# Optimization experiments

Hardware: AMD Instinct MI355X
Metric: run time of the kernel (lower is better)

## Reference

```python
"""One inference step of a hybrid diffusion / flow-matching backbone (4 interleaved layers).

Layer i uses token mixer (i mod 2): 0 = differential attention, 1 = multi-head latent attention.
Each layer is one gated mixer sub-layer with sandwich RMSNorm and adaLN modulation.

Inputs:
  x_prompt      (BATCH, SEQ, D_MODEL)            context tokens of new requests (group i)
  x_sample      (DEC_BATCH, DEC_SEQ, D_MODEL)    noisy latent grid tokens (group ii)
  cache_diff_k  (DEC_BATCH, N_DIFF, PAST_LEN, DA_HEADS, 2, DA_DH)  context keys, diff-attn layers
  cache_diff_v  (DEC_BATCH, N_DIFF, PAST_LEN, DA_HEADS, DA_DV)     context values, diff-attn layers
  cache_mla_ckv (DEC_BATCH, N_MLA, PAST_LEN, MLA_KV_LORA)          compressed context KV latents
  cache_mla_kpe (DEC_BATCH, N_MLA, PAST_LEN, MLA_ROPE)             decoupled context keys (no position)
  c             (DEC_BATCH, D_MODEL)  conditioning of latent requests
  c_ctx         (D_MODEL,)            learned constant conditioning of context tokens
  then weights (layer-stacked).
Output tuple:
  (y_prompt (BATCH, SEQ, D_MODEL), y_sample (DEC_BATCH, DEC_SEQ, D_MODEL),
   state_diff_k (BATCH, N_DIFF, SEQ, DA_HEADS, 2, DA_DH), state_diff_v (BATCH, N_DIFF, SEQ, DA_HEADS, DA_DV),
   state_mla_ckv (BATCH, N_MLA, SEQ, MLA_KV_LORA), state_mla_kpe (BATCH, N_MLA, SEQ, MLA_ROPE))
with N_DIFF = ceil(DEPTH/2), N_MLA = floor(DEPTH/2).
"""
import math
import jax, jax.numpy as jnp
from jax import lax

D_MODEL = 1024
BATCH = 16
SEQ = 256
DEPTH = 4
DEC_BATCH = 4
DEC_SEQ = 1024
PAST_LEN = 256

GRID_W = 64
N_MIXERS = 2
MIX_WIDTH = D_MODEL
DA_HEADS = 8
DA_DH = 64
DA_DV = 2 * DA_DH
DA_IN = 2 * DA_HEADS * 2 * DA_DH + DA_HEADS * DA_DV + MIX_WIDTH
MLA_HEADS = 8
MLA_Q_LORA = 384
MLA_KV_LORA = 256
MLA_NOPE = 128
MLA_ROPE = 64
MLA_DV = 128
MLA_IN = MLA_Q_LORA + MLA_KV_LORA + MLA_ROPE + MIX_WIDTH
ROPE_THETA = 10000.0
NORM_EPS = 1e-6
Q_BLOCK = 128


F32 = jnp.float32


def rmsnorm(x, g):
    xf = x.astype(F32)
    y = xf * lax.rsqrt(jnp.mean(xf * xf, axis=-1, keepdims=True) + NORM_EPS)
    return (y * g.astype(F32)).astype(x.dtype)


def axial_rope(n_tokens, dim):
    rows = n_tokens // GRID_W
    row = jnp.repeat(jnp.arange(rows), GRID_W).astype(F32)
    col = jnp.tile(jnp.arange(GRID_W), rows).astype(F32)
    n_freq = dim // 4
    inv = ROPE_THETA ** (-jnp.arange(n_freq, dtype=F32) / n_freq)
    ang = jnp.concatenate([row[:, None] * inv, col[:, None] * inv], axis=-1)
    return jnp.cos(ang), jnp.sin(ang)


def apply_rope(x, cos, sin):
    shape = (cos.shape[0],) + (1,) * (x.ndim - 3) + (cos.shape[-1],)
    cos = cos.reshape(shape)
    sin = sin.reshape(shape)
    xf = x.astype(F32)
    half = x.shape[-1] // 2
    x1, x2 = xf[..., :half], xf[..., half:]
    out = jnp.concatenate([x1 * cos - x2 * sin, x1 * sin + x2 * cos], axis=-1)
    return out.astype(x.dtype)


def ada_mod(cond, w, b):
    m = jax.nn.silu(cond) @ w + b
    if m.ndim == 2:
        m = m[:, None, :]
    shift, scale, gate = jnp.split(m, 3, axis=-1)
    return shift, scale, gate


def map_query_blocks(fn, q):
    b, s = q.shape[0], q.shape[1]
    if s % Q_BLOCK != 0 or s <= Q_BLOCK:
        return fn(q)
    nb = s // Q_BLOCK
    qb = jnp.swapaxes(q.reshape((b, nb, Q_BLOCK) + q.shape[2:]), 0, 1)
    out = jnp.swapaxes(lax.map(fn, qb), 0, 1)
    return out.reshape((b, s) + out.shape[3:])


def diff_project(h, w_in):
    b, s = h.shape[:2]
    proj = h @ w_in
    nq = DA_HEADS * 2 * DA_DH
    q, k, v, gate = jnp.split(proj, [nq, 2 * nq, 2 * nq + DA_HEADS * DA_DV], axis=-1)
    q = q.reshape(b, s, DA_HEADS, 2, DA_DH)
    k = k.reshape(b, s, DA_HEADS, 2, DA_DH)
    v = v.reshape(b, s, DA_HEADS, DA_DV)
    return q, k, v, gate


def diff_attend(q, k, v, gate, lam, lam_init, g_sub):
    scale = DA_DH ** -0.5

    def block(qb):
        s = jnp.einsum('bqhcd,bkhcd->bhcqk', qb, k, preferred_element_type=F32) * scale
        p = jax.nn.softmax(s, axis=-1)
        w = p[:, :, 0] - lam * p[:, :, 1]
        return jnp.einsum('bhqk,bkhe->bqhe', w.astype(v.dtype), v)

    o = map_query_blocks(block, q)
    o = rmsnorm(o, g_sub) * (1.0 - lam_init)
    b, sq = o.shape[:2]
    return o.reshape(b, sq, MIX_WIDTH) * jax.nn.silu(gate)


def mla_project(h, w_in, g_qa, w_qb, g_kva):
    b, s = h.shape[:2]
    proj = h @ w_in
    q_a, kv_a, k_pe, gate = jnp.split(
        proj, [MLA_Q_LORA, MLA_Q_LORA + MLA_KV_LORA, MLA_Q_LORA + MLA_KV_LORA + MLA_ROPE], axis=-1)
    q = (rmsnorm(q_a, g_qa) @ w_qb).reshape(b, s, MLA_HEADS, MLA_NOPE + MLA_ROPE)
    c_kv = rmsnorm(kv_a, g_kva)
    return q, c_kv, k_pe, gate


def mla_rope(q, k_pe, cos, sin):
    q_pe = apply_rope(q[..., MLA_NOPE:], cos, sin)
    q = jnp.concatenate([q[..., :MLA_NOPE], q_pe], axis=-1)
    return q, apply_rope(k_pe, cos, sin)


def mla_attend(q, c_kv, k_pe, gate, w_kvb):
    b, sk = c_kv.shape[:2]
    kv = (c_kv @ w_kvb).reshape(b, sk, MLA_HEADS, MLA_NOPE + MLA_DV)
    k_nope, v = kv[..., :MLA_NOPE], kv[..., MLA_NOPE:]
    k = jnp.concatenate(
        [k_nope, jnp.broadcast_to(k_pe[:, :, None, :], (b, sk, MLA_HEADS, MLA_ROPE))], axis=-1)
    scale = (MLA_NOPE + MLA_ROPE) ** -0.5

    def block(qb):
        s = jnp.einsum('bqhd,bkhd->bhqk', qb, k, preferred_element_type=F32) * scale
        p = jax.nn.softmax(s, axis=-1)
        return jnp.einsum('bhqk,bkhe->bqhe', p.astype(v.dtype), v)

    o = map_query_blocks(block, q)
    sq = o.shape[1]
    return o.reshape(b, sq, MIX_WIDTH) * jax.nn.silu(gate)


def setup_inputs(seed: int = 0) -> dict:
    key = jax.random.key(seed)
    ks = iter(jax.random.split(key, 32))
    n_diff = (DEPTH + 1) // 2
    n_mla = DEPTH // 2

    def nrm(shape, scale=1.0):
        return jax.random.normal(next(ks), shape, F32) * scale

    def gain(shape):
        return 1.0 + nrm(shape, 0.05)

    return {
        'x_prompt': nrm((BATCH, SEQ, D_MODEL)),
        'x_sample': nrm((DEC_BATCH, DEC_SEQ, D_MODEL)),
        'cache_diff_k': nrm((DEC_BATCH, n_diff, PAST_LEN, DA_HEADS, 2, DA_DH)),
        'cache_diff_v': nrm((DEC_BATCH, n_diff, PAST_LEN, DA_HEADS, DA_DV)),
        'cache_mla_ckv': nrm((DEC_BATCH, n_mla, PAST_LEN, MLA_KV_LORA)),
        'cache_mla_kpe': nrm((DEC_BATCH, n_mla, PAST_LEN, MLA_ROPE)),
        'c': nrm((DEC_BATCH, D_MODEL)),
        'c_ctx': nrm((D_MODEL,)),
        'w_ada': nrm((DEPTH, D_MODEL, 3 * D_MODEL), 0.5 * D_MODEL ** -0.5),
        'b_ada': nrm((DEPTH, 3 * D_MODEL), 0.01),
        'g_pre': gain((DEPTH, D_MODEL)),
        'g_post': gain((DEPTH, D_MODEL)),
        'w_out': nrm((DEPTH, MIX_WIDTH, D_MODEL), MIX_WIDTH ** -0.5),
        'da_w_in': nrm((n_diff, D_MODEL, DA_IN), D_MODEL ** -0.5),
        'da_lam_q1': nrm((n_diff, DA_DH), 0.1),
        'da_lam_k1': nrm((n_diff, DA_DH), 0.1),
        'da_lam_q2': nrm((n_diff, DA_DH), 0.1),
        'da_lam_k2': nrm((n_diff, DA_DH), 0.1),
        'da_g_sub': gain((n_diff, DA_DV)),
        'mla_w_in': nrm((n_mla, D_MODEL, MLA_IN), D_MODEL ** -0.5),
        'mla_g_qa': gain((n_mla, MLA_Q_LORA)),
        'mla_w_qb': nrm((n_mla, MLA_Q_LORA, MLA_HEADS * (MLA_NOPE + MLA_ROPE)), MLA_Q_LORA ** -0.5),
        'mla_g_kva': gain((n_mla, MLA_KV_LORA)),
        'mla_w_kvb': nrm((n_mla, MLA_KV_LORA, MLA_HEADS * (MLA_NOPE + MLA_DV)), MLA_KV_LORA ** -0.5),
    }


def reference(x_prompt, x_sample, cache_diff_k, cache_diff_v, cache_mla_ckv, cache_mla_kpe,
              c, c_ctx, w_ada, b_ada, g_pre, g_post, w_out,
              da_w_in, da_lam_q1, da_lam_k1, da_lam_q2, da_lam_k2, da_g_sub,
              mla_w_in, mla_g_qa, mla_w_qb, mla_g_kva, mla_w_kvb):
    x_ctx = x_prompt
    x_lat = x_sample
    s_lat = x_lat.shape[1]
    rope_da = axial_rope(s_lat, DA_DH)
    rope_mla = axial_rope(s_lat, MLA_ROPE)
    st_dk, st_dv, st_ckv, st_kpe = [], [], [], []

    for i in range(DEPTH):
        j = i // N_MIXERS
        kind = i % N_MIXERS
        sh_c, sc_c, gt_c = ada_mod(c_ctx, w_ada[i], b_ada[i])
        sh_l, sc_l, gt_l = ada_mod(c, w_ada[i], b_ada[i])
        hc = rmsnorm(x_ctx, g_pre[i]) * (1.0 + sc_c) + sh_c
        hl = rmsnorm(x_lat, g_pre[i]) * (1.0 + sc_l) + sh_l

        if kind == 0:
            lam_init = 0.8 - 0.6 * math.exp(-0.3 * i)
            lam = (jnp.exp(jnp.sum(da_lam_q1[j].astype(F32) * da_lam_k1[j].astype(F32)))
                   - jnp.exp(jnp.sum(da_lam_q2[j].astype(F32) * da_lam_k2[j].astype(F32)))
                   + lam_init)
            qc, kc, vc, gc = diff_project(hc, da_w_in[j])
            st_dk.append(kc)
            st_dv.append(vc)
            oc = diff_attend(qc, kc, vc, gc, lam, lam_init, da_g_sub[j])
            ql, kl, vl, gl = diff_project(hl, da_w_in[j])
            ql = apply_rope(ql, *rope_da)
            kl = apply_rope(kl, *rope_da)
            kl = jnp.concatenate([kl, cache_diff_k[:, j]], axis=1)
            vl = jnp.concatenate([vl, cache_diff_v[:, j]], axis=1)
            ol = diff_attend(ql, kl, vl, gl, lam, lam_init, da_g_sub[j])
        else:
            qc, ckv_c, kpe_c, gc = mla_project(hc, mla_w_in[j], mla_g_qa[j], mla_w_qb[j], mla_g_kva[j])
            st_ckv.append(ckv_c)
            st_kpe.append(kpe_c)
            oc = mla_attend(qc, ckv_c, kpe_c, gc, mla_w_kvb[j])
            ql, ckv_l, kpe_l, gl = mla_project(hl, mla_w_in[j], mla_g_qa[j], mla_w_qb[j], mla_g_kva[j])
            ql, kpe_l = mla_rope(ql, kpe_l, *rope_mla)
            ckv_all = jnp.concatenate([ckv_l, cache_mla_ckv[:, j]], axis=1)
            kpe_all = jnp.concatenate([kpe_l, cache_mla_kpe[:, j]], axis=1)
            ol = mla_attend(ql, ckv_all, kpe_all, gl, mla_w_kvb[j])

        x_ctx = x_ctx + gt_c * rmsnorm(oc @ w_out[i], g_post[i])
        x_lat = x_lat + gt_l * rmsnorm(ol @ w_out[i], g_post[i])

    state_diff_k = jnp.stack(st_dk, axis=1)
    state_diff_v = jnp.stack(st_dv, axis=1)
    state_mla_ckv = jnp.stack(st_ckv, axis=1)
    state_mla_kpe = jnp.stack(st_kpe, axis=1)
    return (x_ctx, x_lat, state_diff_k, state_diff_v, state_mla_ckv, state_mla_kpe)
```

## Files before the change

### kernel.hip

```cpp
#include <hip/hip_runtime.h>
#include <hip/hip_cooperative_groups.h>
#include <cstdio>
namespace cg = cooperative_groups;

#ifndef MULTI_LAUNCH
#define MULTI_LAUNCH 0
#endif

typedef unsigned short u16;
typedef __attribute__((ext_vector_type(8))) short bf16x8;
typedef __attribute__((ext_vector_type(4))) float f32x4;
typedef __attribute__((ext_vector_type(4))) unsigned u32x4;
typedef __attribute__((ext_vector_type(2))) unsigned u32x2;

#define DEVI __device__ __forceinline__

struct Params {
  const float* in[24];
  float* out;
  unsigned char* ws;
  int ph_lo, ph_hi;
};

constexpr size_t MBy = 1u << 20;
constexpr size_t WS_WOUT = 0;
constexpr size_t WS_WDAIN = 8 * MBy;
constexpr size_t WS_WMLAIN = 24 * MBy;
constexpr size_t WS_WQB = 31 * MBy;
constexpr size_t WS_WKVB = 34 * MBy;
constexpr size_t WS_WKVBG = 36 * MBy;
constexpr size_t WS_ADA = 38 * MBy;
constexpr size_t WS_ROPE = 39 * MBy;
constexpr size_t WS_MISC = 40 * MBy;
constexpr size_t WS_H = 41 * MBy;
constexpr size_t WS_O = WS_H;
constexpr size_t WS_Q = 57 * MBy;
constexpr size_t WS_T = WS_Q;
constexpr size_t WS_CTXK = 81 * MBy;
constexpr size_t WS_KDLAT = 93 * MBy;
constexpr size_t WS_VTCTX = 113 * MBy;
constexpr size_t WS_VTLATD = 121 * MBy;
constexpr size_t WS_VTLATM = 141 * MBy;
constexpr size_t WS_G = 151 * MBy;
constexpr size_t WS_QA = 167 * MBy;
constexpr size_t WS_CKVA = 173 * MBy;
constexpr size_t WS_SSQQ = 183 * MBy;
constexpr size_t WS_SSQKV = 184 * MBy;
constexpr size_t WS_KMLAT = 185 * MBy;
constexpr size_t WS_KVRAW = 215 * MBy;
constexpr size_t KDLAT_J = (size_t)4 * 1280 * 1024;
constexpr size_t VTLATD_J = (size_t)4 * 8 * 128 * 1280;
constexpr size_t CKVA_J = (size_t)9216 * 256;
constexpr size_t KMLAT_J = (size_t)4 * 8 * 1280 * 192;

constexpr size_t OUT_Y = 0;
constexpr size_t OUT_SK = 8388608;
constexpr size_t OUT_SV = 16777216;
constexpr size_t OUT_CKV = 25165824;
constexpr size_t OUT_KPE = 27262976;

constexpr float EPS = 1e-6f;
constexpr float LOG2E = 1.4426950408889634f;

enum { I_XP = 0, I_XS, I_CDK, I_CDV, I_CCKV, I_CKPE, I_C, I_CCTX, I_WADA, I_BADA, I_GPRE, I_GPOST, I_WOUT,
       I_DAWIN, I_LQ1, I_LK1, I_LQ2, I_LK2, I_GSUB, I_MWIN, I_GQA, I_WQB, I_GKVA, I_WKVB };

DEVI int tidx() { int t = threadIdx.x; asm volatile("" : "+v"(t)); return t; }
DEVI u16 f2bf(float f) {
  unsigned u = __float_as_uint(f);
  u += 0x7fffu + ((u >> 16) & 1u);
  return (u16)(u >> 16);
}
typedef __attribute__((ext_vector_type(2))) float f32x2_t;
typedef __attribute__((ext_vector_type(2))) __bf16 bf16x2_t;
DEVI unsigned pk2(float a, float b) {
  f32x2_t v = {a, b};
  bf16x2_t r = __builtin_convertvector(v, bf16x2_t);
  return __builtin_bit_cast(unsigned, r);
}
DEVI float bf2f(unsigned v) { return __uint_as_float(v << 16); }
DEVI void st_bf4(u16* p, f32x4 v) {
  uint2 u; u.x = pk2(v[0], v[1]); u.y = pk2(v[2], v[3]);
  *(uint2*)p = u;
}
DEVI void st_pair(u16* p, int g, f32x4 a, f32x4 b) {
  const bool odd = g & 1;
  f32x4 send, recv;
#pragma unroll
  for (int i = 0; i < 4; ++i) send[i] = odd ? a[i] : b[i];
#pragma unroll
  for (int i = 0; i < 4; ++i) recv[i] = __shfl_xor(send[i], 16, 64);
  f32x4 lo, hi;
#pragma unroll
  for (int i = 0; i < 4; ++i) { lo[i] = odd ? recv[i] : a[i]; hi[i] = odd ? b[i] : recv[i]; }
  u32x4 u;
  u[0] = pk2(lo[0], lo[1]); u[1] = pk2(lo[2], lo[3]); u[2] = pk2(hi[0], hi[1]); u[3] = pk2(hi[2], hi[3]);
  *(u32x4*)(p + (odd ? 16 : 0) + (g >> 1) * 8) = u;
}
DEVI void st_f4(float* p, f32x4 v) { *(float4*)p = make_float4(v[0], v[1], v[2], v[3]); }
DEVI f32x4 mfma16(bf16x8 a, bf16x8 b, f32x4 c) { return __builtin_amdgcn_mfma_f32_16x16x32_bf16(a, b, c, 0, 0, 0); }
DEVI float silu(float x) { return x * __builtin_amdgcn_rcpf(1.f + __builtin_amdgcn_exp2f(-1.4426950408889634f * x)); }
DEVI float xshfl(float v, int m) { return __shfl_xor(v, m, 64); }

DEVI void rope4(f32x4& x1, f32x4& x2, const float* cs, const float* sn) {
  float4 c = *(const float4*)cs; float4 s = *(const float4*)sn;
  f32x4 a = x1, b = x2;
  x1[0] = a[0] * c.x - b[0] * s.x; x2[0] = a[0] * s.x + b[0] * c.x;
  x1[1] = a[1] * c.y - b[1] * s.y; x2[1] = a[1] * s.y + b[1] * c.y;
  x1[2] = a[2] * c.z - b[2] * s.z; x2[2] = a[2] * s.z + b[2] * c.z;
  x1[3] = a[3] * c.w - b[3] * s.w; x2[3] = a[3] * s.w + b[3] * c.w;
}

constexpr int LDT = 64;
constexpr int TILE_ELEMS = 128 * LDT;
constexpr int SMEM_BYTES = 2 * (64 * 144 + 128 * 72) * 2;

template <bool SWAP>
DEVI void gemm_core(const u16* __restrict__ A, int lda, const u16* __restrict__ B, int ldb, int K,
                    int m0, int n0, u16* smem, f32x4 (&acc)[8][4]) {
  const int tid = tidx(), lane = tid & 63, w = tid >> 6;
  const int wm = w >> 1, wn = w & 1;
  const int g = lane >> 4, li = lane & 15;
  u16* As = smem;
  u16* Bs = smem + 256 * 64;
  const int lr = tid >> 3, lc = (tid & 7) * 8;
  const u16* ap = A + (size_t)(m0 + lr) * lda + lc;
  const u16* bp = B + (size_t)(n0 + lr) * ldb + lc;
  const int wsw = (((tid & 7) ^ (lr & 7)) * 8);
  u16* sa = As + lr * 64 + wsw;
  u16* sb = Bs + lr * 64 + wsw;
  const int rs0 = ((g ^ (li & 7)) * 8), rs1 = (((4 + g) ^ (li & 7)) * 8);
  const u16* Ard = As + (wm * 128 + li) * 64;
  const u16* Brd = Bs + (wn * 64 + li) * 64;
  u32x4 ra[8], rb[4];
#define GLOAD(KT_) { const int k0_ = (KT_) << 6; \
    _Pragma("unroll") for (int i = 0; i < 8; ++i) ra[i] = *(const u32x4*)(ap + (size_t)i * 32 * lda + k0_); \
    _Pragma("unroll") for (int i = 0; i < 4; ++i) rb[i] = *(const u32x4*)(bp + (size_t)i * 32 * ldb + k0_); }
#define SSTORE() { _Pragma("unroll") for (int i = 0; i < 8; ++i) *(u32x4*)(sa + 32 * i * 64) = ra[i]; \
    _Pragma("unroll") for (int i = 0; i < 4; ++i) *(u32x4*)(sb + 32 * i * 64) = rb[i]; }
#define FRAGS(RS) { _Pragma("unroll") for (int t = 0; t < 8; ++t) fa[t] = *(const bf16x8*)(Ard + t * 16 * 64 + (RS)); \
    _Pragma("unroll") for (int t = 0; t < 4; ++t) fb[t] = *(const bf16x8*)(Brd + t * 16 * 64 + (RS)); }
#define MMA() _Pragma("unroll") for (int mt = 0; mt < 8; ++mt) _Pragma("unroll") for (int nt = 0; nt < 4; ++nt) \
      acc[mt][nt] = SWAP ? mfma16(fb[nt], fa[mt], acc[mt][nt]) : mfma16(fa[mt], fb[nt], acc[mt][nt]);
  const int KT = K >> 6;
  bf16x8 fa[8], fb[4];
  GLOAD(0);
  for (int kt = 0; kt < KT; ++kt) {
    __syncthreads();
    SSTORE();
    __syncthreads();
    GLOAD((kt + 1 < KT ? kt + 1 : KT - 1));
    FRAGS(rs0);
    __builtin_amdgcn_sched_barrier(0);
    MMA();
    __builtin_amdgcn_sched_barrier(0);
    FRAGS(rs1);
    __builtin_amdgcn_sched_barrier(0);
    MMA();
  }
#undef GLOAD
#undef SSTORE
#undef FRAGS
#undef MMA
}

DEVI void zero_acc(f32x4 (&acc)[8][4]) {
#pragma unroll
  for (int i = 0; i < 8; ++i)
#pragma unroll
    for (int k = 0; k < 4; ++k) acc[i][k] = (f32x4){0.f, 0.f, 0.f, 0.f};
}


DEVI int xcd_remap(int l, int total) {
  int q = l >> 3;
  if ((q | 63) < (total >> 3))
    q = (q & ~63) | ((q & 31) << 1) | ((q >> 5) & 1);
  return (l & 7) * (total >> 3) + q;
}
DEVI void patch_tile(int v, int NT, int PN, int& mt, int& nt) {
  const int psz = 4 * PN, p = v / psz, i = v - p * psz, npn = NT / PN;
  const int pm = p / npn, pn = p - pm * npn;
  const int im = i / PN, in = i - im * PN;
  mt = pm * 4 + im;
  nt = pn * PN + in;
}

DEVI void tile_diff_in(const Params& P, int j, int tile, u16* smem) {
  int tm_, tn_; patch_tile(xcd_remap(tile, 1024), 32, 8, tm_, tn_);
  const int m0 = tm_ * 256, n0 = tn_ * 128;
  const int region = n0 >> 10;
  const u16* A = (const u16*)(P.ws + WS_H);
  const u16* B = (const u16*)(P.ws + WS_WDAIN) + (size_t)j * 4096 * 1024;
  f32x4 acc[8][4];
  zero_acc(acc);
  if (region == 2) gemm_core<false>(A, 1024, B, 1024, 1024, m0, n0, smem, acc);
  else gemm_core<true>(A, 1024, B, 1024, 1024, m0, n0, smem, acc);

  const int lane = tidx() & 63, w = tidx() >> 6, wm = w >> 1, wn = w & 1, g = lane >> 4, li = lane & 15;
  const int mb = m0 + wm * 128, nb = n0 + wn * 64;
  const bool isLat = mb >= 4096;
  const int b = mb >> 8, sb = mb & 255, bl = (mb - 4096) >> 10, tb = (mb - 4096) & 1023;
// ... 493 lines not shown
    if (it < 256) {
      const int iv = xcd_remap(it, 256);
      const int bl = iv >> 6, h = (iv >> 3) & 7, qt = iv & 7;
      const u16* Kb = (const u16*)(P.ws + WS_KMLAT) + (size_t)j * KMLAT_J + (size_t)(bl * 8 + h) * 1280 * 192;
      const u16* Vt = (const u16*)(P.ws + WS_VTLATM) + (size_t)(bl * 8 + h) * 128 * 1280;
      attn_item<false>(P, Q, 1536, 4096 + bl * 1024 + qt * 128, Kb, 192, Vt, 1280, h, 0.f, 0.f, nullptr, smem);
    } else {
      const int i2 = xcd_remap(it - 256, 256), b = i2 >> 4, h = (i2 >> 1) & 7, qt = i2 & 1;
      const u16* Kb = (const u16*)(P.ws + WS_CTXK) + (size_t)(b * 8 + h) * 256 * 192;
      const u16* Vt = (const u16*)(P.ws + WS_VTCTX) + (size_t)(b * 8 + h) * 128 * 256;
      attn_item<false>(P, Q, 1536, b * 256 + qt * 128, Kb, 192, Vt, 256, h, 0.f, 0.f, nullptr, smem);
    }
  }
}

DEVI float wave_sum(float v) {
  v += xshfl(v, 1); v += xshfl(v, 2); v += xshfl(v, 4); v += xshfl(v, 8); v += xshfl(v, 16); v += xshfl(v, 32);
  return v;
}

DEVI void ew_phase(const Params& P, int layer) {
  const int lane = tidx() & 63, w = tidx() >> 6;
  const float* ada = (const float*)(P.ws + WS_ADA);
  const u16* T = (const u16*)(P.ws + WS_T);
  u16* H = (u16*)(P.ws + WS_H);
  const int nl = layer + 1;
  for (int r0 = blockIdx.x * 4 + w; r0 < 4096; r0 += gridDim.x * 4) {
    float4 x[2][4], t[2][4];
#pragma unroll
    for (int q = 0; q < 2; ++q) {
      const int row = r0 + q * 4096;
      const float* xsrc = (layer <= 0) ? (q == 0 ? P.in[I_XP] + (size_t)row * 1024 : P.in[I_XS] + (size_t)(row - 4096) * 1024)
                                       : P.out + OUT_Y + (size_t)row * 1024;
#pragma unroll
      for (int i = 0; i < 4; ++i) x[q][i] = *(const float4*)(xsrc + lane * 4 + i * 256);
      if (layer >= 0) {
#pragma unroll
        for (int i = 0; i < 4; ++i) {
          const u32x2 tv = *(const u32x2*)(T + (size_t)row * 1024 + lane * 4 + i * 256);
          t[q][i] = make_float4(bf2f(tv[0] & 0xffffu), bf2f(tv[0] >> 16), bf2f(tv[1] & 0xffffu), bf2f(tv[1] >> 16));
        }
      }
    }
#pragma unroll
    for (int q = 0; q < 2; ++q) {
      const int row = r0 + q * 4096;
      const int cond = q == 0 ? 0 : 1 + (r0 >> 10);
      if (layer >= 0) {
        float ss = 0.f;
#pragma unroll
        for (int i = 0; i < 4; ++i)
          ss += t[q][i].x * t[q][i].x + t[q][i].y * t[q][i].y + t[q][i].z * t[q][i].z + t[q][i].w * t[q][i].w;
        ss = wave_sum(ss);
        const float rt = rsqrtf(ss * (1.f / 1024.f) + EPS);
        const float* gate = ada + (size_t)(layer * 5 + cond) * 3072 + 2048;
        const float* gp = P.in[I_GPOST] + layer * 1024;
#pragma unroll
        for (int i = 0; i < 4; ++i) {
          const int c = lane * 4 + i * 256;
          const float4 ga = *(const float4*)(gate + c);
          const float4 gq = *(const float4*)(gp + c);
          x[q][i].x += ga.x * (t[q][i].x * rt * gq.x);
          x[q][i].y += ga.y * (t[q][i].y * rt * gq.y);
          x[q][i].z += ga.z * (t[q][i].z * rt * gq.z);
          x[q][i].w += ga.w * (t[q][i].w * rt * gq.w);
          *(float4*)(P.out + OUT_Y + (size_t)row * 1024 + c) = x[q][i];
        }
      }
      if (nl < 4) {
        float ss = 0.f;
#pragma unroll
        for (int i = 0; i < 4; ++i)
          ss += x[q][i].x * x[q][i].x + x[q][i].y * x[q][i].y + x[q][i].z * x[q][i].z + x[q][i].w * x[q][i].w;
        ss = wave_sum(ss);
        const float rx = rsqrtf(ss * (1.f / 1024.f) + EPS);
        const float* sh = ada + (size_t)(nl * 5 + cond) * 3072;
        const float* sc = sh + 1024;
        const float* gpre = P.in[I_GPRE] + nl * 1024;
#pragma unroll
        for (int i = 0; i < 4; ++i) {
          const int c = lane * 4 + i * 256;
          const float4 s1 = *(const float4*)(sh + c);
          const float4 s2 = *(const float4*)(sc + c);
          const float4 gq = *(const float4*)(gpre + c);
          f32x4 hv;
          hv[0] = x[q][i].x * rx * gq.x * (1.f + s2.x) + s1.x;
          hv[1] = x[q][i].y * rx * gq.y * (1.f + s2.y) + s1.y;
          hv[2] = x[q][i].z * rx * gq.z * (1.f + s2.z) + s1.z;
          hv[3] = x[q][i].w * rx * gq.w * (1.f + s2.w) + s1.w;
          st_bf4(H + (size_t)row * 1024 + c, hv);
        }
      }
    }
  }
}

DEVI void tr_tile(const float* __restrict__ src, int lds, int k0, int n0, int nvalid, u16* __restrict__ dst, int ldd,
                  const float* kscale, float* tile) {
  const int tid = tidx();
  float4 v[4];
#pragma unroll
  for (int i = 0; i < 4; ++i) {
    const int idx = tid + 256 * i, kk = idx >> 4, c4 = (idx & 15) * 4;
    v[i] = (n0 + c4 < nvalid) ? *(const float4*)(src + (size_t)(k0 + kk) * lds + n0 + c4) : make_float4(0.f, 0.f, 0.f, 0.f);
    if (kscale) { const float ks = kscale[k0 + kk]; v[i].x *= ks; v[i].y *= ks; v[i].z *= ks; v[i].w *= ks; }
  }
  __syncthreads();
#pragma unroll
  for (int i = 0; i < 4; ++i) {
    const int idx = tid + 256 * i, kk = idx >> 4, c4 = (idx & 15) * 4;
    float* tp = tile + kk * 65 + c4;
    tp[0] = v[i].x; tp[1] = v[i].y; tp[2] = v[i].z; tp[3] = v[i].w;
  }
  __syncthreads();
#pragma unroll
  for (int i = 0; i < 2; ++i) {
    const int c = tid + 256 * i, nn = c >> 3, kc = (c & 7) * 8;
    const float* tp = tile + kc * 65 + nn;
    u32x4 u;
    u[0] = pk2(tp[0], tp[65]); u[1] = pk2(tp[2 * 65], tp[3 * 65]); u[2] = pk2(tp[4 * 65], tp[5 * 65]); u[3] = pk2(tp[6 * 65], tp[7 * 65]);
    *(u32x4*)(dst + (size_t)(n0 + nn) * ldd + k0 + kc) = u;
  }
}

constexpr int N_ADA = 384;
constexpr int N_TWOUT = 1024, N_TDAIN = 2048, N_TMLAIN = 896, N_TQB = 288, N_TKVB = 256, N_TCV = 512;
constexpr int N_ROPE = 128, N_LAM = 1, N_CDK = 1024, N_CCKV = 256, N_CKPE = 64;
constexpr int P0_ITEMS = N_ADA + N_TWOUT + N_TDAIN + N_TMLAIN + N_TQB + N_TKVB + N_TCV + N_ROPE + N_LAM + N_CDK + N_CCKV + N_CKPE;

constexpr int PI_A = N_ADA, PI_D = PI_A + N_TWOUT, PI_M = PI_D + N_TDAIN, PI_Q = PI_M + N_TMLAIN, PI_K = PI_Q + N_TQB, PI_C = PI_K + N_TKVB;
DEVI int prep_map(int set, int n) {
  int lo[4], hi[4];
  if (set == 0)      { lo[0] = 0;          hi[0] = PI_A;        lo[1] = PI_A;       hi[1] = PI_A + 256;  lo[2] = PI_D;        hi[2] = PI_D + 1024; lo[3] = PI_C;       hi[3] = P0_ITEMS; }
  else if (set == 1) { lo[0] = PI_M;       hi[0] = PI_M + 448;  lo[1] = PI_Q;       hi[1] = PI_Q + 144;  lo[2] = PI_K;        hi[2] = PI_K + 128;  lo[3] = PI_A + 256; hi[3] = PI_A + 512; }
  else if (set == 2) { lo[0] = PI_D + 1024; hi[0] = PI_D + 2048; lo[1] = PI_A + 512; hi[1] = PI_A + 768;  lo[2] = 0;           hi[2] = 0;           lo[3] = 0;          hi[3] = 0; }
  else               { lo[0] = PI_M + 448; hi[0] = PI_M + 896;  lo[1] = PI_Q + 144; hi[1] = PI_Q + 288;  lo[2] = PI_K + 128;  hi[2] = PI_K + 256;  lo[3] = PI_A + 768; hi[3] = PI_A + 1024; }
#pragma unroll
  for (int r = 0; r < 4; ++r) {
    const int c = hi[r] - lo[r];
    if (n < c) return lo[r] + n;
    n -= c;
  }
  return -1;
}

DEVI void prep_phase(const Params& P, u16* smem, int set, int bid, int nb) {
  float* fs = (float*)smem;
  const int tid = tidx();
  for (int n = bid; ; n += nb) {
    const int item = prep_map(set, n);
    if (item < 0) break;
    int it = item;
    if (it < N_ADA) {
      const int layer = it / 96, cgp = it % 96;
      float* sc = fs;
      float* red = fs + 5120;
      __syncthreads();
      for (int idx = tid; idx < 5120; idx += 256) {
        const int cnd = idx >> 10, k = idx & 1023;
        const float v = cnd == 0 ? P.in[I_CCTX][k] : P.in[I_C][(cnd - 1) * 1024 + k];
        sc[idx] = silu(v);
      }
      __syncthreads();
      const int col = tid & 31, kg = tid >> 5;
      const float* wp = P.in[I_WADA] + (size_t)layer * 1024 * 3072 + cgp * 32 + col;
      float a0 = 0.f, a1 = 0.f, a2 = 0.f, a3 = 0.f, a4 = 0.f;
#pragma unroll 16
      for (int k = kg * 128; k < kg * 128 + 128; ++k) {
        const float wv = wp[(size_t)k * 3072];
        a0 += sc[k] * wv; a1 += sc[1024 + k] * wv; a2 += sc[2048 + k] * wv; a3 += sc[3072 + k] * wv; a4 += sc[4096 + k] * wv;
      }
      red[(kg * 5 + 0) * 32 + col] = a0; red[(kg * 5 + 1) * 32 + col] = a1; red[(kg * 5 + 2) * 32 + col] = a2;
      red[(kg * 5 + 3) * 32 + col] = a3; red[(kg * 5 + 4) * 32 + col] = a4;
      __syncthreads();
      if (tid < 160) {
        const int cnd = tid >> 5, c2 = tid & 31;
        float s = P.in[I_BADA][layer * 3072 + cgp * 32 + c2];
#pragma unroll
        for (int q = 0; q < 8; ++q) s += red[(q * 5 + cnd) * 32 + c2];
        ((float*)(P.ws + WS_ADA))[(size_t)(layer * 5 + cnd) * 3072 + cgp * 32 + c2] = s;
      }
      continue;
    }
    it -= N_ADA;
    if (it < N_TWOUT) {
      const int l = it >> 8, kt = (it >> 4) & 15, nt = it & 15;
      tr_tile(P.in[I_WOUT] + (size_t)l * 1024 * 1024, 1024, kt * 64, nt * 64, 1024,
              (u16*)(P.ws + WS_WOUT) + (size_t)l * 1024 * 1024, 1024, nullptr, fs);
      continue;
    }
    it -= N_TWOUT;
    if (it < N_TDAIN) {
      const int l = it >> 10, kt = (it >> 6) & 15, nt = it & 63;
      tr_tile(P.in[I_DAWIN] + (size_t)l * 1024 * 4096, 4096, kt * 64, nt * 64, 4096,
              (u16*)(P.ws + WS_WDAIN) + (size_t)l * 4096 * 1024, 1024, nullptr, fs);
      continue;
    }
    it -= N_TDAIN;
    if (it < N_TMLAIN) {
      const int l = it / 448, r = it % 448, kt = r / 28, nt = r % 28;
      tr_tile(P.in[I_MWIN] + (size_t)l * 1024 * 1728, 1728, kt * 64, nt * 64, 1728,
              (u16*)(P.ws + WS_WMLAIN) + (size_t)l * 1792 * 1024, 1024, nullptr, fs);
      continue;
    }
    it -= N_TMLAIN;
    if (it < N_TQB) {
      const int l = it / 144, r = it % 144, kt = r / 24, nt = r % 24;
      tr_tile(P.in[I_WQB] + (size_t)l * 384 * 1536, 1536, kt * 64, nt * 64, 1536,
              (u16*)(P.ws + WS_WQB) + (size_t)l * 1536 * 384, 384, P.in[I_GQA] + l * 384, fs);
      continue;
    }
    it -= N_TQB;
    if (it < N_TKVB) {
      const int l = it >> 7, kt = (it >> 5) & 3, nt = it & 31;
      tr_tile(P.in[I_WKVB] + (size_t)l * 256 * 2048, 2048, kt * 64, nt * 64, 2048,
              (u16*)(P.ws + WS_WKVB) + (size_t)l * 2048 * 256, 256, nullptr, fs);
      tr_tile(P.in[I_WKVB] + (size_t)l * 256 * 2048, 2048, kt * 64, nt * 64, 2048,
              (u16*)(P.ws + WS_WKVBG) + (size_t)l * 2048 * 256, 256, P.in[I_GKVA] + l * 256, fs);
      continue;
    }
    it -= N_TKVB;
    if (it < N_TCV) {
      const int grp = it >> 3, sub = it & 7, bl = grp >> 4, jj = (grp >> 3) & 1, h = grp & 7, pt = sub >> 1, et = sub & 1;
      const float* src = P.in[I_CDV] + ((size_t)(bl * 2 + jj) * 256) * 1024 + h * 128;
      u16* dst = (u16*)(P.ws + WS_VTLATD) + (size_t)jj * VTLATD_J + (size_t)(bl * 8 + h) * 128 * 1280 + 1024;
      tr_tile(src, 1024, pt * 64, et * 64, 128, dst, 1280, nullptr, fs);
      continue;
    }
    it -= N_TCV;
    if (it < N_ROPE) {
      const int idx = it * 256 + tid, t = idx >> 5, p = idx & 31, f = p & 15;
      const float inv = exp2f(-(float)f * (13.287712379549449f / 16.f));
      const float pos = (p < 16) ? (float)(t >> 6) : (float)(t & 63);
      float sn, cs;
      sincosf(pos * inv, &sn, &cs);
      float* rc = (float*)(P.ws + WS_ROPE);
      rc[idx] = cs;
      rc[1024 * 32 + idx] = sn;
      continue;
    }
    it -= N_ROPE;
    if (it < N_LAM) {
      if (tid < 2) {
        const int jd = tid;
        float s1 = 0.f, s2 = 0.f;
        for (int d = 0; d < 64; ++d) {
          s1 += P.in[I_LQ1][jd * 64 + d] * P.in[I_LK1][jd * 64 + d];
          s2 += P.in[I_LQ2][jd * 64 + d] * P.in[I_LK2][jd * 64 + d];
        }
        const float li = 0.8f - 0.6f * expf(-0.3f * (float)(2 * jd));
        float* lamv = (float*)(P.ws + WS_MISC);
        lamv[jd * 2] = expf(s1) - expf(s2) + li;
        lamv[jd * 2 + 1] = li;
      }
      continue;
    }
    it -= N_LAM;
    if (it < N_CDK) {
      const size_t e0 = ((size_t)it * 256 + tid) * 8;
      const int col = e0 & 1023, p = (e0 >> 10) & 255, jj = (e0 >> 18) & 1, bl = (int)(e0 >> 19);
      const float4 a = *(const float4*)(P.in[I_CDK] + e0);
      const float4 b = *(const float4*)(P.in[I_CDK] + e0 + 4);
      uint4 u; u.x = pk2(a.x, a.y); u.y = pk2(a.z, a.w); u.z = pk2(b.x, b.y); u.w = pk2(b.z, b.w);
      *(uint4*)((u16*)(P.ws + WS_KDLAT) + (size_t)jj * KDLAT_J + ((size_t)(bl * 1280 + 1024 + p)) * 1024 + col) = u;
      continue;
    }
    it -= N_CDK;
    if (it < N_CCKV) {
      const size_t e0 = ((size_t)it * 256 + tid) * 8;
      const int col = e0 & 255, p = (e0 >> 8) & 255, jj = (e0 >> 16) & 1, bl = (int)(e0 >> 17);
      const float4 a = *(const float4*)(P.in[I_CCKV] + e0);
      const float4 b = *(const float4*)(P.in[I_CCKV] + e0 + 4);
      uint4 u; u.x = pk2(a.x, a.y); u.y = pk2(a.z, a.w); u.z = pk2(b.x, b.y); u.w = pk2(b.z, b.w);
      *(uint4*)((u16*)(P.ws + WS_CKVA) + (size_t)jj * CKVA_J + ((size_t)(4096 + bl * 1280 + 1024 + p)) * 256 + col) = u;
      continue;
    }
    it -= N_CCKV;
    {
      const size_t e0 = ((size_t)it * 256 + tid) * 8;
      const int d = e0 & 63, p = (e0 >> 6) & 255, jj = (e0 >> 14) & 1, bl = (int)(e0 >> 15);
      const float4 a = *(const float4*)(P.in[I_CKPE] + e0);
      const float4 b = *(const float4*)(P.in[I_CKPE] + e0 + 4);
      uint4 u; u.x = pk2(a.x, a.y); u.y = pk2(a.z, a.w); u.z = pk2(b.x, b.y); u.w = pk2(b.z, b.w);
      u16* dst = (u16*)(P.ws + WS_KMLAT) + (size_t)jj * KMLAT_J + ((size_t)(bl * 8) * 1280 + 1024 + p) * 192 + 128 + d;
#pragma unroll
      for (int h = 0; h < 8; ++h) *(uint4*)(dst + (size_t)h * 1280 * 192) = u;
    }
  }
}

DEVI void mla_b_phase(const Params& P, int j, u16* smem) {
  constexpr int NQ = 32 * 12, NKV = 36 * 16, NNORM = 64;
  for (int it = blockIdx.x; it < NKV + NQ + NNORM; it += gridDim.x) {
    if (it < NKV) tile_kvb(P, j, it, smem);
    else if (it < NKV + NQ) tile_qb(P, j, it - NKV, smem);
    else {
      const int lane = tidx() & 63, w = tidx() >> 6;
      const float* ssq = (const float*)(P.ws + WS_SSQKV);
      const float4 gk = *(const float4*)(P.in[I_GKVA] + j * 256 + lane * 4);
      for (int r = w; r < 64; r += 4) {
        const int row = (it - NKV - NQ) * 64 + r;
        const float4 s4 = *(const float4*)(ssq + (size_t)row * 4);
        const float rr = rsqrtf((s4.x + s4.y + s4.z + s4.w) * (1.f / 256.f) + EPS);
        float* p = P.out + OUT_CKV + ((size_t)(((row >> 8) * 2 + j) * 256 + (row & 255))) * 256 + lane * 4;
        float4 v = *(const float4*)((const float*)(P.ws + WS_KVRAW) + (size_t)row * 256 + lane * 4);
        v.x *= rr * gk.x; v.y *= rr * gk.y; v.z *= rr * gk.z; v.w *= rr * gk.w;
        *(float4*)p = v;
      }
    }
  }
}


#define XB_TMO      128
#define XB_XCNT(j)  (256  + 64 * (j))
#define XB_XSUB(j)  (1280 + 64 * (j))
#define XB_XGEN(j)  (2304 + 64 * (j))
#define XB_TOP      3328
#define XB_TOPGEN   3392
#define XCD_BAR_WORDS 3456
#define XB_SPIN_CAP (1u << 22)
#define LAS __attribute__((address_space(3)))
DEVI unsigned xb_ld(unsigned* p) { return __hip_atomic_load(p, __ATOMIC_RELAXED, __HIP_MEMORY_SCOPE_AGENT); }
DEVI unsigned xb_add(unsigned* p, unsigned v) { return __hip_atomic_fetch_add(p, v, __ATOMIC_RELAXED, __HIP_MEMORY_SCOPE_AGENT); }
DEVI unsigned xb_xcc_id() { return (unsigned)__builtin_amdgcn_s_getreg((3 << 11) | 20) & 0xFu; }
#define XB_SPIN(cond, bar) do { unsigned _sp = 0; while (cond) { __builtin_amdgcn_s_sleep(1); \
    if ((++_sp & 255u) == 0u) { if (xb_ld(&(bar)[XB_TMO])) break; if (_sp > XB_SPIN_CAP) { atomicAdd(&(bar)[XB_TMO], 1u); break; } } } } while (0)
struct XcdBarrier { unsigned* bar; unsigned x; volatile LAS unsigned* st; };
DEVI XcdBarrier xcd_barrier_post(unsigned* bar, volatile LAS unsigned* st) {
  XcdBarrier b; b.bar = bar; b.x = xb_xcc_id(); b.st = st;
  if (threadIdx.x == 0) (void)xb_add(&bar[XB_XCNT(b.x)], 1u);
  return b;
}
DEVI void xcd_barrier_complete(unsigned* bar, unsigned x, unsigned& nloc, unsigned& nx) {
  const unsigned G = gridDim.x * gridDim.y * gridDim.z;
  unsigned sum, cnt, mine, sp = 0u;
  for (;;) {
    sum = 0u; cnt = 0u; mine = 0u;
#pragma unroll
    for (unsigned j = 0; j < 16; ++j) { const unsigned c = xb_ld(&bar[XB_XCNT(j)]); sum += c; cnt += (c > 0u) ? 1u : 0u; mine = (j == x) ? c : mine; }
    if (sum == G) break;
    __builtin_amdgcn_s_sleep(1);
    if ((++sp & 255u) == 0u) { if (xb_ld(&bar[XB_TMO])) break; if (sp > XB_SPIN_CAP) { atomicAdd(&bar[XB_TMO], 1u); break; } }
  }
  nloc = mine > 0u ? mine : 1u; nx = cnt > 0u ? cnt : 1u;
}
DEVI void xcd_barrier(const XcdBarrier& b) {
  asm volatile("s_waitcnt vmcnt(0)" ::: "memory");
  __syncthreads();
  if (threadIdx.x == 0) {
    unsigned* bar = b.bar;
    __builtin_amdgcn_s_waitcnt(0);
    unsigned nloc = b.st[0], nx = b.st[1];
    if (nloc == 0u) { xcd_barrier_complete(bar, b.x, nloc, nx); b.st[0] = nloc; b.st[1] = nx; }
    const unsigned old = xb_add(&bar[XB_XSUB(b.x)], 1u);
    const unsigned gen = old / nloc;
    if (old + 1u == (gen + 1u) * nloc) {
      __builtin_amdgcn_fence(__ATOMIC_RELEASE, "agent");
      asm volatile("s_waitcnt vmcnt(0)" ::: "memory");
      const unsigned og = xb_add(&bar[XB_TOP], 1u);
      const unsigned tg = og / nx;
      if (og + 1u == (tg + 1u) * nx) xb_add(&bar[XB_TOPGEN], 1u);
      else XB_SPIN(xb_ld(&bar[XB_TOPGEN]) == tg, bar);
      __builtin_amdgcn_fence(__ATOMIC_ACQUIRE, "agent");
      xb_add(&bar[XB_XGEN(b.x)], 1u);
      asm volatile("s_waitcnt vmcnt(0)" ::: "memory");
    } else {
      XB_SPIN(xb_ld(&bar[XB_XGEN(b.x)]) == gen, bar);
      __builtin_amdgcn_fence(__ATOMIC_ACQUIRE, "agent");
      asm volatile("s_waitcnt vmcnt(0)" ::: "memory");
    }
  }
  __syncthreads();
}
constexpr size_t WS_BAR = WS_MISC + 65536;

#ifndef EN
#define EN 0xFF
#endif
DEVI void run_phase(const Params& P, int ph, u16* smem) {
  if (ph == 0) { if (EN & 1) prep_phase(P, smem, 0, blockIdx.x, gridDim.x); return; }
  if (ph == 1) { if (EN & 2) ew_phase(P, -1); return; }
  int layer, sub;
  if (ph < 6) { layer = 0; sub = ph - 2; }
  else if (ph < 11) { layer = 1; sub = ph - 6; }
  else if (ph < 15) { layer = 2; sub = ph - 11; }
  else { layer = 3; sub = ph - 15; }
  const int j = layer >> 1;
  if ((layer & 1) == 0) {
    if (sub == 0) { if (EN & 4) for (int t = blockIdx.x; t < 32 * 32; t += gridDim.x) tile_diff_in(P, j, t, smem); }
    else if (sub == 1) { if (EN & 8) attn_diff_phase(P, j, smem); }
    else if (sub == 2) {
      if (EN & 16) for (int t = blockIdx.x; t < 32 * 8; t += gridDim.x) tile_out(P, layer, t, smem);
      const int pset = layer == 0 ? 1 : 3;
      if (gridDim.x >= 512) { if (blockIdx.x >= 256) prep_phase(P, smem, pset, blockIdx.x - 256, gridDim.x - 256); }
      else prep_phase(P, smem, pset, blockIdx.x, gridDim.x);
    }
    else { if (EN & 2) ew_phase(P, layer); }
  } else {
    if (sub == 0) { if (EN & 32) for (int t = blockIdx.x; t < 32 * 14; t += gridDim.x) tile_mla_in(P, j, t, smem); }
    else if (sub == 1) { if (EN & 64) mla_b_phase(P, j, smem); }
    else if (sub == 2) { if (EN & 128) attn_mla_phase(P, j, smem); }
    else if (sub == 3) {
      if (EN & 16) for (int t = blockIdx.x; t < 32 * 8; t += gridDim.x) tile_out(P, layer, t, smem);
      if (layer == 1) {
        if (gridDim.x >= 512) { if (blockIdx.x >= 256) prep_phase(P, smem, 2, blockIdx.x - 256, gridDim.x - 256); }
        else prep_phase(P, smem, 2, blockIdx.x, gridDim.x);
      }
    }
    else { if (EN & 2) ew_phase(P, layer); }
  }
}

constexpr int N_PHASES = 20;

__global__ void __launch_bounds__(256, 2) fwd_megakernel(Params P) {
  __shared__ __attribute__((aligned(16))) u16 smem[SMEM_BYTES / 2];
  __shared__ uint4 xb_words;
  if (threadIdx.x == 0) xb_words = make_uint4(0u, 0u, 0u, 0u);
  __syncthreads();
  XcdBarrier xb = xcd_barrier_post((unsigned*)(P.ws + WS_BAR), (volatile LAS unsigned*)&xb_words);
  for (int ph = P.ph_lo; ph < P.ph_hi; ++ph) {
    Params Pl = P;
    {
      size_t zoff = 0;
      asm volatile("" : "+s"(zoff));
      Pl.ws = P.ws + zoff;
      Pl.out = P.out + zoff;
    }
    run_phase(Pl, ph, smem);
#ifdef REP_MASK
    {
      int kind;
      if (ph == 0) kind = 1; else if (ph == 1) kind = 2;
      else { int layer, sub; if (ph < 6) { layer = 0; sub = ph - 2; } else if (ph < 11) { layer = 1; sub = ph - 6; } else if (ph < 15) { layer = 2; sub = ph - 11; } else { layer = 3; sub = ph - 15; }
        if ((layer & 1) == 0) kind = sub == 0 ? 4 : sub == 1 ? 8 : sub == 2 ? 16 : 2;
        else kind = sub == 0 ? 32 : sub == 1 ? 64 : sub == 2 ? 128 : sub == 3 ? 16 : 2; }
      if (kind & REP_MASK) { xcd_barrier(xb); run_phase(Pl, ph, smem); }
    }
#endif
    if (ph + 1 < P.ph_hi) {
      if (P.ph_hi > 1000) cg::this_grid().sync();
      xcd_barrier(xb);
    }
#ifdef EXTRA_SYNCS
    for (int q = 0; q < EXTRA_SYNCS; ++q) xcd_barrier(xb);
#endif
  }
}

extern "C" void kernel_launch(void* const* d_in, const int* in_sizes, int n_in, void* d_out, int out_size, void* d_ws,
                              size_t ws_size, hipStream_t stream) {
  static int grid_blocks = 0;
  if (!grid_blocks) {
    int dev = 0, cus = 0, per_cu = 0;
    (void)hipGetDevice(&dev);
    (void)hipDeviceGetAttribute(&cus, hipDeviceAttributeMultiprocessorCount, dev);
    (void)hipOccupancyMaxActiveBlocksPerMultiprocessor(&per_cu, fwd_megakernel, 256, 0);
    if (per_cu < 1) per_cu = 1;
    if (per_cu > 2) per_cu = 2;
    grid_blocks = cus * per_cu;
  }
  if (hipMemsetAsync((unsigned char*)d_ws + WS_BAR, 0, 16384, stream) != hipSuccess) { fprintf(stderr, "memset failed\n"); return; }
  Params p{};
  for (int i = 0; i < 24; ++i) p.in[i] = (const float*)d_in[i];
  p.out = (float*)d_out;
  p.ws = (unsigned char*)d_ws;
#if MULTI_LAUNCH
  for (int ph = 0; ph < N_PHASES; ++ph) {
    p.ph_lo = ph; p.ph_hi = ph + 1;
    hipLaunchKernelGGL(fwd_megakernel, dim3(grid_blocks), dim3(256), 0, stream, p);
  }
#else
  p.ph_lo = 0; p.ph_hi = N_PHASES;
  void* args[] = {&p};
  hipError_t e = hipLaunchCooperativeKernel((void*)fwd_megakernel, dim3(grid_blocks), dim3(256), args, 0, stream);
  if (e != hipSuccess) fprintf(stderr, "cooperative launch failed: %s (grid %d)\n", hipGetErrorString(e), grid_blocks);
#endif
}
```

Before: 1.093 ms.

## Split adaLN GEMV over K with float4 loads and a separate reduce phase

```diff
diff --git a/kernel.hip b/kernel.hip
--- a/kernel.hip
+++ b/kernel.hip
@@ -48,6 +48,8 @@
 constexpr size_t WS_SSQKV = 184 * MBy;
 constexpr size_t WS_KMLAT = 185 * MBy;
 constexpr size_t WS_KVRAW = 215 * MBy;
+constexpr size_t WS_BAR = WS_MISC + 65536;
+constexpr size_t WS_ADAP = 219 * MBy;
 constexpr size_t KDLAT_J = (size_t)4 * 1280 * 1024;
 constexpr size_t VTLATD_J = (size_t)4 * 8 * 128 * 1280;
 constexpr size_t CKVA_J = (size_t)9216 * 256;
@@ -847,33 +849,42 @@
     if (item < 0) break;
     int it = item;
     if (it < N_ADA) {
-      const int layer = it / 96, cgp = it % 96;
+      const int layer = it / 96, r96 = it % 96, cgp = r96 >> 3, ks = r96 & 7;
       float* sc = fs;
-      float* red = fs + 5120;
+      float* red = fs + 640;
       __syncthreads();
-      for (int idx = tid; idx < 5120; idx += 256) {
-        const int cnd = idx >> 10, k = idx & 1023;
+      for (int idx = tid; idx < 640; idx += 256) {
+        const int cnd = idx >> 7, k = ks * 128 + (idx & 127);
         const float v = cnd == 0 ? P.in[I_CCTX][k] : P.in[I_C][(cnd - 1) * 1024 + k];
         sc[idx] = silu(v);
       }
       __syncthreads();
-      const int col = tid & 31, kg = tid >> 5;
-      const float* wp = P.in[I_WADA] + (size_t)layer * 1024 * 3072 + cgp * 32 + col;
-      float a0 = 0.f, a1 = 0.f, a2 = 0.f, a3 = 0.f, a4 = 0.f;
-#pragma unroll 16
-      for (int k = kg * 128; k < kg * 128 + 128; ++k) {
-        const float wv = wp[(size_t)k * 3072];
-        a0 += sc[k] * wv; a1 += sc[1024 + k] * wv; a2 += sc[2048 + k] * wv; a3 += sc[3072 + k] * wv; a4 += sc[4096 + k] * wv;
-      }
-      red[(kg * 5 + 0) * 32 + col] = a0; red[(kg * 5 + 1) * 32 + col] = a1; red[(kg * 5 + 2) * 32 + col] = a2;
-      red[(kg * 5 + 3) * 32 + col] = a3; red[(kg * 5 + 4) * 32 + col] = a4;
+      const int c4 = tid & 63, wv_ = tid >> 6;
+      const float* wp = P.in[I_WADA] + (size_t)layer * 1024 * 3072 + (size_t)(ks * 128 + wv_ * 32) * 3072 + cgp * 256 + c4 * 4;
+      float a[5][4];
+#pragma unroll
+      for (int c = 0; c < 5; ++c)
+#pragma unroll
+        for (int q = 0; q < 4; ++q) a[c][q] = 0.f;
+#pragma unroll 8
+      for (int i = 0; i < 32; ++i) {
+        const float4 wv = *(const float4*)(wp + (size_t)i * 3072);
+#pragma unroll
+        for (int c = 0; c < 5; ++c) {
+          const float sv = sc[c * 128 + wv_ * 32 + i];
+          a[c][0] += sv * wv.x; a[c][1] += sv * wv.y; a[c][2] += sv * wv.z; a[c][3] += sv * wv.w;
+        }
+      }
+#pragma unroll
+      for (int c = 0; c < 5; ++c)
+#pragma unroll
+        for (int q = 0; q < 4; ++q) red[(wv_ * 5 + c) * 256 + c4 * 4 + q] = a[c][q];
       __syncthreads();
-      if (tid < 160) {
-        const int cnd = tid >> 5, c2 = tid & 31;
-        float s = P.in[I_BADA][layer * 3072 + cgp * 32 + c2];
-#pragma unroll
-        for (int q = 0; q < 8; ++q) s += red[(q * 5 + cnd) * 32 + c2];
-        ((float*)(P.ws + WS_ADA))[(size_t)(layer * 5 + cnd) * 3072 + cgp * 32 + c2] = s;
+      float* part = (float*)(P.ws + WS_ADAP) + (size_t)((layer * 12 + cgp) * 8) * 1280;
+#pragma unroll
+      for (int c = 0; c < 5; ++c) {
+        const float v = ((red[(0 * 5 + c) * 256 + tid] + red[(1 * 5 + c) * 256 + tid]) + red[(2 * 5 + c) * 256 + tid]) + red[(3 * 5 + c) * 256 + tid];
+        part[(size_t)ks * 1280 + c * 256 + tid] = v;
       }
       continue;
     }
@@ -1068,14 +1079,31 @@
   }
   __syncthreads();
 }
-constexpr size_t WS_BAR = WS_MISC + 65536;
+
+DEVI void ada_reduce_phase(const Params& P) {
+  const float* part = (const float*)(P.ws + WS_ADAP);
+  float* ada = (float*)(P.ws + WS_ADA);
+  for (int i = blockIdx.x * 256 + tidx(); i < 4 * 5 * 768; i += gridDim.x * 256) {
+    const int n4 = i % 768, lc = i / 768, c = lc % 5, layer = lc / 5, n = n4 * 4, cgp = n >> 8, col = n & 255;
+    float4 sum = *(const float4*)(P.in[I_BADA] + layer * 3072 + n);
+    const float* pp = part + (size_t)((layer * 12 + cgp) * 8) * 1280 + c * 256 + col;
+#pragma unroll
+    for (int q = 0; q < 8; ++q) {
+      const float4 v = *(const float4*)(pp + (size_t)q * 1280);
+      sum.x += v.x; sum.y += v.y; sum.z += v.z; sum.w += v.w;
+    }
+    *(float4*)(ada + (size_t)(layer * 5 + c) * 3072 + n) = sum;
+  }
+}
 
 #ifndef EN
 #define EN 0xFF
 #endif
 DEVI void run_phase(const Params& P, int ph, u16* smem) {
   if (ph == 0) { if (EN & 1) prep_phase(P, smem, 0, blockIdx.x, gridDim.x); return; }
-  if (ph == 1) { if (EN & 2) ew_phase(P, -1); return; }
+  if (ph == 1) { ada_reduce_phase(P); return; }
+  if (ph == 2) { if (EN & 2) ew_phase(P, -1); return; }
+  ph -= 1;
   int layer, sub;
   if (ph < 6) { layer = 0; sub = ph - 2; }
   else if (ph < 11) { layer = 1; sub = ph - 6; }
@@ -1107,7 +1135,7 @@
   }
 }
 
-constexpr int N_PHASES = 20;
+constexpr int N_PHASES = 21;
 
 __global__ void __launch_bounds__(256, 2) fwd_megakernel(Params P) {
   __shared__ __attribute__((aligned(16))) u16 smem[SMEM_BYTES / 2];
```

After: 1.046 ms. -4.3%, faster.
